# Performance work log

Hardware: AMD Instinct MI355X
Metric: run time of the kernel (lower is better)

## Reference

```python
import jax, jax.numpy as jnp
from jax import lax
import numpy as np


D_MODEL = 1024
BATCH = 4
SEQ = 8192
DEPTH = 1

HEAD_DIM = 64
N_HEADS_A = 8
N_HEADS_B = 8
DIL_PATTERNS = ((128, 1), (512, 4), (2048, 16))
BAND_BLOCK = 128
ROT_DIM = HEAD_DIM // 4
ROPE_THETA = 500000.0
NSA_GROUPS = 2
NSA_HPG = N_HEADS_B // NSA_GROUPS
CMP_LEN = 32
CMP_STRIDE = 16
CMP_HIDDEN = 4 * HEAD_DIM
SLC_BLOCK = 64
SLC_TOPK = 16
WIN = 512
Q_CHUNK = 128
D_FF = 2816
CONV_W = 3
ALPHA = (2 * DEPTH) ** 0.25
BETA = (8 * DEPTH) ** -0.25
LN_EPS = 1e-5
NEG = -1e30
MIX_WIDTH = (N_HEADS_A + N_HEADS_B) * HEAD_DIM
IN_SPLITS = (N_HEADS_A * HEAD_DIM,) * 3 + (N_HEADS_B * HEAD_DIM,) + (NSA_GROUPS * HEAD_DIM,) * 6 + (N_HEADS_B * 3,)
IN_WIDTH = sum(IN_SPLITS)


def layer_norm(x, g=None, b=None):
    xf = x.astype(jnp.float32)
    mu = jnp.mean(xf, -1, keepdims=True)
    var = jnp.mean(jnp.square(xf - mu), -1, keepdims=True)
    y = (xf - mu) * lax.rsqrt(var + LN_EPS)
    if g is not None:
        y = y * g.astype(jnp.float32) + b.astype(jnp.float32)
    return y.astype(x.dtype)


def partial_rope(t, pos):
    inv = 1.0 / (ROPE_THETA ** (jnp.arange(0, ROT_DIM, 2, dtype=jnp.float32) / ROT_DIM))
    ang = pos.astype(jnp.float32)[:, None] * inv[None, :]
    cos, sin = jnp.cos(ang), jnp.sin(ang)
    half = ROT_DIM // 2
    t1 = t[..., :half].astype(jnp.float32)
    t2 = t[..., half:ROT_DIM].astype(jnp.float32)
    rot = jnp.concatenate([t1 * cos - t2 * sin, t1 * sin + t2 * cos], -1).astype(t.dtype)
    return jnp.concatenate([rot, t[..., ROT_DIM:]], -1)


def masked_exp(s, mask, axis):
    s = jnp.where(mask, s, NEG)
    m = jnp.max(s, axis=axis, keepdims=True)
    p = jnp.where(mask, jnp.exp(s - m), 0.0)
    return p, m, jnp.sum(p, axis=axis, keepdims=True)


def band_attention(q, k, v, reach):
    L, hd = q.shape[-2], q.shape[-1]
    n = -(-L // BAND_BLOCK)
    lead = q.shape[:-2]
    padq = [(0, 0)] * len(lead) + [(0, n * BAND_BLOCK - L), (0, 0)]
    padk = [(0, 0)] * len(lead) + [(BAND_BLOCK, n * BAND_BLOCK - L), (0, 0)]
    qb = jnp.pad(q, padq).reshape(*lead, n, BAND_BLOCK, hd)

    def kv_blocks(t):
        t = jnp.pad(t, padk).reshape(*lead, n + 1, BAND_BLOCK, hd)
        return jnp.concatenate([t[..., :-1, :, :], t[..., 1:, :, :]], axis=-2)

    kb, vb = kv_blocks(k), kv_blocks(v)
    s = jnp.einsum('...nqd,...nkd->...nqk', qb, kb).astype(jnp.float32) * (hd ** -0.5)
    blk = jnp.arange(n)[:, None, None] * BAND_BLOCK
    qpos = blk + jnp.arange(BAND_BLOCK)[None, :, None]
    kpos = blk - BAND_BLOCK + jnp.arange(2 * BAND_BLOCK)[None, None, :]
    dist = qpos - kpos
    mask = (dist >= 0) & (dist <= reach) & (kpos >= 0)
    p, m, den = masked_exp(s, mask, -1)
    o = jnp.einsum('...nqk,...nkd->...nqd', p, vb) / den
    lse = (m + jnp.log(den))[..., 0]
    o = o.reshape(*lead, n * BAND_BLOCK, hd)[..., :L, :]
    lse = lse.reshape(*lead, n * BAND_BLOCK)[..., :L]
    return o, lse


def dilated_attention(q, k, v):
    B, H, S, hd = q.shape
    outs, lses = [], []
    for window, dil in DIL_PATTERNS:
        L = -(-S // dil)

        def by_residue(t):
            t = jnp.pad(t, ((0, 0), (0, 0), (0, L * dil - S), (0, 0)))
            return t.reshape(B, H, L, dil, hd).transpose(0, 1, 3, 2, 4)

        o, lse = band_attention(by_residue(q), by_residue(k), by_residue(v), window // dil)
        outs.append(o.transpose(0, 1, 3, 2, 4).reshape(B, H, L * dil, hd)[:, :, :S])
        lses.append(lse.transpose(0, 1, 3, 2).reshape(B, H, L * dil)[:, :, :S])
    w = jax.nn.softmax(jnp.stack(lses, 0), axis=0)[..., None]
    return jnp.sum(w * jnp.stack(outs, 0), axis=0).astype(q.dtype)


def compress(t, pe, w1, w2):
    B, G, S, hd = t.shape
    n = S // CMP_STRIDE
    r = CMP_LEN // CMP_STRIDE
    chunks = t.reshape(B, G, n, CMP_STRIDE, hd)
    blocks = jnp.concatenate([chunks[:, :, j:n - r + 1 + j] for j in range(r)], axis=3)
    blocks = (blocks + pe).reshape(B, G, n - r + 1, CMP_LEN * hd)
    return jax.nn.gelu(blocks @ w1) @ w2


def nsa_attention(q, kc, vc, ks, vs, kw, vw, gate_logits, pe, w_ck1, w_ck2, w_cv1, w_cv2):
    B, Hb, S, hd = q.shape
    G, HG = NSA_GROUPS, NSA_HPG
    scale = hd ** -0.5
    qg = q.reshape(B, G, HG, S, hd)
    gates = jax.nn.sigmoid(gate_logits.astype(jnp.float32)).reshape(B, S, G, HG, 3).transpose(0, 2, 3, 1, 4)
    kcc = compress(kc, pe, w_ck1, w_ck2)
    vcc = compress(vc, pe, w_cv1, w_cv2)
    NC = kcc.shape[2]
    NS = S // SLC_BLOCK
    topk = min(SLC_TOPK, NS)
    cmp_start = jnp.arange(NC) * CMP_STRIDE
    cmp_end = cmp_start + CMP_LEN - 1
    sel_start = jnp.arange(NS) * SLC_BLOCK
    overlap = jnp.clip(jnp.minimum(cmp_start[:, None] + CMP_LEN, sel_start[None, :] + SLC_BLOCK)
                       - jnp.maximum(cmp_start[:, None], sel_start[None, :]), 0, None).astype(jnp.float32) / CMP_LEN
    ksb = ks.reshape(B, G, NS, SLC_BLOCK, hd)
    vsb = vs.reshape(B, G, NS, SLC_BLOCK, hd)
    kw_pad = jnp.pad(kw, ((0, 0), (0, 0), (WIN, 0), (0, 0)))
    vw_pad = jnp.pad(vw, ((0, 0), (0, 0), (WIN, 0), (0, 0)))
    bi = jnp.arange(B)[:, None, None, None]
    gi = jnp.arange(G)[None, :, None, None]
    blk_ids = jnp.arange(NS)
    win_off = jnp.arange(Q_CHUNK + WIN) - WIN

    def chunk(c0):
        t = c0 + jnp.arange(Q_CHUNK)
        qc = lax.dynamic_slice_in_dim(qg, c0, Q_CHUNK, axis=3)
        gc = lax.dynamic_slice_in_dim(gates, c0, Q_CHUNK, axis=3)
        s = jnp.einsum('bghqd,bgnd->bghqn', qc, kcc).astype(jnp.float32) * scale
        p, _, den = masked_exp(s, cmp_end[None, :] <= t[:, None], -1)
        p = p / jnp.where(den > 0, den, 1.0)
        o_cmp = jnp.einsum('bghqn,bgnd->bghqd', p, vcc)
        imp = jnp.einsum('bghqn,ns->bgqs', p, overlap)
        cur = (t // SLC_BLOCK)[:, None]
        forced = (blk_ids[None] == cur) | (blk_ids[None] == cur - 1) | (blk_ids[None] == 0)
        valid = blk_ids[None] * SLC_BLOCK <= t[:, None]
        score = jnp.where(forced, 1e9, jnp.where(valid, imp, -1e9))
        _, idx = lax.top_k(score, topk)
        kg = ksb[bi, gi, idx]
        vg = vsb[bi, gi, idx]
        kpos = idx[..., None] * SLC_BLOCK + jnp.arange(SLC_BLOCK)
        smask = (kpos <= t[None, None, :, None, None])[:, :, None]
        s = jnp.einsum('bghqd,bgqkld->bghqkl', qc, kg).astype(jnp.float32) * scale
        p, _, den = masked_exp(s, smask, (-2, -1))
        o_slc = jnp.einsum('bghqkl,bgqkld->bghqd', p, vg) / den[..., 0]
        kwc = lax.dynamic_slice_in_dim(kw_pad, c0, Q_CHUNK + WIN, axis=2)
        vwc = lax.dynamic_slice_in_dim(vw_pad, c0, Q_CHUNK + WIN, axis=2)
        kpos_w = c0 + win_off
        dist = t[:, None] - kpos_w[None, :]
        wmask = (dist >= 0) & (dist < WIN) & (kpos_w[None, :] >= 0)
        s = jnp.einsum('bghqd,bgkd->bghqk', qc, kwc).astype(jnp.float32) * scale
        p, _, den = masked_exp(s, wmask, -1)
        o_win = jnp.einsum('bghqk,bgkd->bghqd', p, vwc) / den
        o = gc[..., 0:1] * o_cmp + gc[..., 1:2] * o_slc + gc[..., 2:3] * o_win
        return o.astype(q.dtype)

    outs = lax.map(chunk, jnp.arange(S // Q_CHUNK) * Q_CHUNK)
    return outs.transpose(1, 0, 4, 2, 3, 5).reshape(B, S, Hb * hd)


def causal_dwconv(a, w, b):
    F = a.shape[-1]
    y = lax.conv_general_dilated(a, w[:, None, :], window_strides=(1,), padding=[(CONV_W - 1, 0)],
                                 dimension_numbers=('NWC', 'WIO', 'NWC'), feature_group_count=F)
    return y + b


def setup_inputs(seed: int = 0) -> dict:
    key = jax.random.key(seed)
    ks = jax.random.split(key, 20)
    L, D, hd, F = DEPTH, D_MODEL, HEAD_DIM, D_FF

    def n(k, shape, s):
        return jax.random.normal(k, shape, jnp.float32) * s

    return {
        'x': n(ks[0], (BATCH, SEQ, D), 1.0),
        'c': n(ks[1], (BATCH, D), 1.0),
        'w_ada': n(ks[2], (L, D, 6 * D), 0.5 * D ** -0.5),
        'b_ada': n(ks[3], (L, 6 * D), 0.01),
        'w_in': n(ks[4], (L, D, IN_WIDTH), D ** -0.5),
        'pe_cmp': n(ks[5], (L, CMP_LEN, hd), 0.02),
        'w_ck1': n(ks[6], (L, CMP_LEN * hd, CMP_HIDDEN), (CMP_LEN * hd) ** -0.5),
        'w_ck2': n(ks[7], (L, CMP_HIDDEN, hd), CMP_HIDDEN ** -0.5),
        'w_cv1': n(ks[8], (L, CMP_LEN * hd, CMP_HIDDEN), (CMP_LEN * hd) ** -0.5),
        'w_cv2': n(ks[9], (L, CMP_HIDDEN, hd), CMP_HIDDEN ** -0.5),
        'w_o': n(ks[10], (L, MIX_WIDTH, D), BETA * MIX_WIDTH ** -0.5),
        'ln1_g': 1.0 + n(ks[11], (L, D), 0.01),
        'ln1_b': n(ks[12], (L, D), 0.01),
        'w_up': n(ks[13], (L, D, 2 * F), D ** -0.5),
        'conv_w': n(ks[14], (L, CONV_W, F), CONV_W ** -0.5),
        'conv_b': n(ks[15], (L, F), 0.01),
        'w_down': n(ks[16], (L, F, D), BETA * F ** -0.5),
        'ln2_g': 1.0 + n(ks[17], (L, D), 0.01),
        'ln2_b': n(ks[18], (L, D), 0.01),
    }


def reference(x, c, w_ada, b_ada, w_in, pe_cmp, w_ck1, w_ck2, w_cv1, w_cv2, w_o, ln1_g, ln1_b,
              w_up, conv_w, conv_b, w_down, ln2_g, ln2_b):
    B, S, D = x.shape
    hd = HEAD_DIM
    pos = jnp.arange(S)
    split_at = np.cumsum(IN_SPLITS)[:-1].tolist()

    def heads(t, nh):
        return t.reshape(B, S, nh, hd).transpose(0, 2, 1, 3)

    for l in range(DEPTH):
        mod = jax.nn.silu(c) @ w_ada[l] + b_ada[l]
        sh1, sc1, g1, sh2, sc2, g2 = [m[:, None, :] for m in jnp.split(mod, 6, axis=-1)]
        u = layer_norm(x) * (1 + sc1) + sh1
        qa, ka, va, qb, kc, vc, ksl, vsl, kw, vw, gl = jnp.split(u @ w_in[l], split_at, axis=-1)
        o_a = dilated_attention(partial_rope(heads(qa, N_HEADS_A), pos),
                                partial_rope(heads(ka, N_HEADS_A), pos),
                                heads(va, N_HEADS_A))
        o_a = o_a.transpose(0, 2, 1, 3).reshape(B, S, N_HEADS_A * hd)
        o_b = nsa_attention(partial_rope(heads(qb, N_HEADS_B), pos),
                            partial_rope(heads(kc, NSA_GROUPS), pos), heads(vc, NSA_GROUPS),
                            partial_rope(heads(ksl, NSA_GROUPS), pos), heads(vsl, NSA_GROUPS),
                            partial_rope(heads(kw, NSA_GROUPS), pos), heads(vw, NSA_GROUPS),
                            gl, pe_cmp[l], w_ck1[l], w_ck2[l], w_cv1[l], w_cv2[l])
        y = jnp.concatenate([o_a, o_b], axis=-1) @ w_o[l]
        x = layer_norm(ALPHA * x + g1 * y, ln1_g[l], ln1_b[l])
        u = layer_norm(x) * (1 + sc2) + sh2
        a_gate, a_val = jnp.split(u @ w_up[l], 2, axis=-1)
        h = jax.nn.gelu(causal_dwconv(a_gate, conv_w[l], conv_b[l])) * a_val
        x = layer_norm(ALPHA * x + g2 * (h @ w_down[l]), ln2_g[l], ln2_b[l])
    return x
```

## Files before the change

### kernel.hip

```cpp
#include <hip/hip_runtime.h>
#include <hip/hip_cooperative_groups.h>
#include <cstdio>
#include <cstdint>
namespace cg = cooperative_groups;

#define LAS __attribute__((address_space(3)))
#define DI __device__ __forceinline__
typedef unsigned short bf16_t;
typedef short bf16x8 __attribute__((ext_vector_type(8)));
typedef float f32x4 __attribute__((ext_vector_type(4)));
typedef float f32x2 __attribute__((ext_vector_type(2)));
typedef float f32x16 __attribute__((ext_vector_type(16)));
typedef unsigned u32x4 __attribute__((ext_vector_type(4)));
typedef unsigned u32x2 __attribute__((ext_vector_type(2)));
typedef __bf16 bf16x2_t __attribute__((ext_vector_type(2)));

constexpr int BATCH = 4, SEQ = 8192, DM = 1024, MROWS = BATCH * SEQ, HD = 64;
constexpr int NIN = 2840, NINP = 3072, FF = 2816, NUP = 2 * FF;
constexpr int NHA = 8, NHB = 8, NG = 2;
constexpr int NCP = 512;
constexpr float ALPHA = 1.189207115002721f, LN_EPS = 1e-5f;
constexpr float C2 = 0.125f * 1.4426950408889634f;
constexpr float LN2F = 0.6931471805599453f;
constexpr float NEGBIG = -1e30f;
// ... 440 lines not shown
}
DI void fa2_pair(FA2& st, const bf16x8 (&kA)[4], const bf16x8 (&vA)[2][2], const bf16x8 (&kB)[4], const bf16x8 (&vB)[2][2], const bf16x8 (&qf)[4],
                 bool sel, bool nmA, unsigned vmA, bool nmB, unsigned vmB) {
    f32x16 sa = MFMA32(kA[0], qf[0], splat16(0.f)), sb = MFMA32(kB[0], qf[0], splat16(0.f));
    sa = MFMA32(kA[1], qf[1], sa); sb = MFMA32(kB[1], qf[1], sb);
    sa = MFMA32(kA[2], qf[2], sa); sb = MFMA32(kB[2], qf[2], sb);
    sa = MFMA32(kA[3], qf[3], sa); sb = MFMA32(kB[3], qf[3], sb);
    if (nmA) {
#pragma unroll
        for (int r = 0; r < 16; ++r) sa[r] = ((vmA >> r) & 1u) ? sa[r] : NEGBIG;
    }
    if (nmB) {
#pragma unroll
        for (int r = 0; r < 16; ++r) sb[r] = ((vmB >> r) & 1u) ? sb[r] : NEGBIG;
    }
    float r0 = fmaxf(fmaxf(sa[0], sa[1]), sa[2]), r1 = fmaxf(fmaxf(sb[0], sb[1]), sb[2]);
#pragma unroll
    for (int r = 3; r < 15; r += 2) { r0 = fmaxf(fmaxf(r0, sa[r]), sa[r + 1]); r1 = fmaxf(fmaxf(r1, sb[r]), sb[r + 1]); }
    float rm = fmaxf(fmaxf(r0, r1), fmaxf(sa[15], sb[15]));
    rm = fmaxf(rm, __shfl_xor(rm, 32));
    const bool valid = sel && (rm > -1e29f);
    const float rel = rm - st.mref;
    const bool need = valid && (rel > 8.0f || !st.inited);
    const float delta = need ? rel : 0.f;
    st.mref += delta;
    if (__builtin_expect(__any(need) != 0, 0)) {
        const float f = __builtin_amdgcn_exp2f(st.inited ? -delta : 0.f);
        asm volatile("s_nop 4\n\tv_mul_f32 %0, %0, %1" : "+v"(st.l) : "v"(f));
#pragma unroll
        for (int r = 0; r < 16; ++r) { asm volatile("v_mul_f32 %0, %0, %1" : "+v"(st.o0[r]) : "v"(f)); asm volatile("v_mul_f32 %0, %0, %1" : "+v"(st.o1[r]) : "v"(f)); }
    }
    st.inited = st.inited || valid;
    const float msub = sel ? st.mref : 1e30f;
    float ls0 = 0.f, ls1 = 0.f;
#pragma unroll
    for (int r = 0; r < 16; ++r) { sa[r] = __builtin_amdgcn_exp2f(sa[r] - msub); sb[r] = __builtin_amdgcn_exp2f(sb[r] - msub); ls0 += sa[r]; ls1 += sb[r]; }
    st.l += ls0 + ls1;
    const bf16x8 pa0 = pack8(sa, 0), pa1 = pack8(sa, 8), pb0 = pack8(sb, 0), pb1 = pack8(sb, 8);
    st.o0 = MFMA32(vA[0][0], pa0, st.o0); st.o1 = MFMA32(vA[1][0], pa0, st.o1);
    st.o0 = MFMA32(vA[0][1], pa1, st.o0); st.o1 = MFMA32(vA[1][1], pa1, st.o1);
    st.o0 = MFMA32(vB[0][0], pb0, st.o0); st.o1 = MFMA32(vB[1][0], pb0, st.o1);
    st.o0 = MFMA32(vB[0][1], pb1, st.o0); st.o1 = MFMA32(vB[1][1], pb1, st.o1);
}
DI void fa2_pair_latev(FA2& st, const bf16x8 (&kA)[4], const LAS unsigned char* vtA, const bf16x8 (&kB)[4], const LAS unsigned char* vtB, const int (&toff)[2][2][2], const bf16x8 (&qf)[4],
                 bool sel, bool nmA, unsigned vmA, bool nmB, unsigned vmB) {
    f32x16 sa = MFMA32(kA[0], qf[0], splat16(0.f)), sb = MFMA32(kB[0], qf[0], splat16(0.f));
    sa = MFMA32(kA[1], qf[1], sa); sb = MFMA32(kB[1], qf[1], sb);
    sa = MFMA32(kA[2], qf[2], sa); sb = MFMA32(kB[2], qf[2], sb);
    sa = MFMA32(kA[3], qf[3], sa); sb = MFMA32(kB[3], qf[3], sb);
    if (nmA) {
#pragma unroll
        for (int r = 0; r < 16; ++r) sa[r] = ((vmA >> r) & 1u) ? sa[r] : NEGBIG;
    }
    if (nmB) {
#pragma unroll
        for (int r = 0; r < 16; ++r) sb[r] = ((vmB >> r) & 1u) ? sb[r] : NEGBIG;
    }
    float r0 = fmaxf(fmaxf(sa[0], sa[1]), sa[2]), r1 = fmaxf(fmaxf(sb[0], sb[1]), sb[2]);
#pragma unroll
    for (int r = 3; r < 15; r += 2) { r0 = fmaxf(fmaxf(r0, sa[r]), sa[r + 1]); r1 = fmaxf(fmaxf(r1, sb[r]), sb[r + 1]); }
    float rm = fmaxf(fmaxf(r0, r1), fmaxf(sa[15], sb[15]));
    rm = fmaxf(rm, __shfl_xor(rm, 32));
    const bool valid = sel && (rm > -1e29f);
    const float rel = rm - st.mref;
    const bool need = valid && (rel > 8.0f || !st.inited);
    const float delta = need ? rel : 0.f;
    st.mref += delta;
    if (__builtin_expect(__any(need) != 0, 0)) {
        const float f = __builtin_amdgcn_exp2f(st.inited ? -delta : 0.f);
        asm volatile("s_nop 4\n\tv_mul_f32 %0, %0, %1" : "+v"(st.l) : "v"(f));
#pragma unroll
        for (int r = 0; r < 16; ++r) { asm volatile("v_mul_f32 %0, %0, %1" : "+v"(st.o0[r]) : "v"(f)); asm volatile("v_mul_f32 %0, %0, %1" : "+v"(st.o1[r]) : "v"(f)); }
    }
    st.inited = st.inited || valid;
    const float msub = sel ? st.mref : 1e30f;
    float ls0 = 0.f, ls1 = 0.f;
#pragma unroll
    for (int r = 0; r < 16; ++r) { sa[r] = __builtin_amdgcn_exp2f(sa[r] - msub); sb[r] = __builtin_amdgcn_exp2f(sb[r] - msub); ls0 += sa[r]; ls1 += sb[r]; }
    st.l += ls0 + ls1;
    const bf16x8 pa0 = pack8(sa, 0), pa1 = pack8(sa, 8), pb0 = pack8(sb, 0), pb1 = pack8(sb, 8);
    asm volatile("" ::: "memory");
    bf16x8 vA[2][2], vB[2][2];
    read_v_tr(vtA, toff, vA); read_v_tr(vtB, toff, vB);
    st.o0 = MFMA32(vA[0][0], pa0, st.o0); st.o1 = MFMA32(vA[1][0], pa0, st.o1);
    st.o0 = MFMA32(vA[0][1], pa1, st.o0); st.o1 = MFMA32(vA[1][1], pa1, st.o1);
    st.o0 = MFMA32(vB[0][0], pb0, st.o0); st.o1 = MFMA32(vB[1][0], pb0, st.o1);
    st.o0 = MFMA32(vB[0][1], pb1, st.o0); st.o1 = MFMA32(vB[1][1], pb1, st.o1);
}
DI void load_k(bf16x8 (&kf)[4], const bf16_t* krow, int hi) {
#pragma unroll
    for (int kk = 0; kk < 4; ++kk) kf[kk] = *(const bf16x8*)(krow + 16 * kk + 8 * hi);
}
DI void load_vt(bf16x8 (&vf)[2][2], const bf16_t* vt, int i32, int hi) {
#pragma unroll
    for (int db = 0; db < 2; ++db)
#pragma unroll
        for (int ks = 0; ks < 2; ++ks) vf[db][ks] = *(const bf16x8*)(vt + (32 * db + i32) * 32 + 16 * ks + 8 * hi);
}
DI void store_o(bf16_t* dst, const f32x16& o0, const f32x16& o1, float scale, int hi) {
#pragma unroll
    for (int g4 = 0; g4 < 4; ++g4) {
        u32x2 a; a.x = pk2(o0[4 * g4] * scale, o0[4 * g4 + 1] * scale); a.y = pk2(o0[4 * g4 + 2] * scale, o0[4 * g4 + 3] * scale);
        u32x2 b; b.x = pk2(o1[4 * g4] * scale, o1[4 * g4 + 1] * scale); b.y = pk2(o1[4 * g4 + 2] * scale, o1[4 * g4 + 3] * scale);
        *(u32x2*)(dst + 8 * g4 + 4 * hi) = a; *(u32x2*)(dst + 32 + 8 * g4 + 4 * hi) = b;
    }
}
template <class KAddr, class VAddr, class NeedF, class MaskF>
DI void fa2_loop(FA2& st, const bf16x8 (&qf)[4], int t_first, int t_last, KAddr kaddr, VAddr vaddr, NeedF needmask, MaskF maskf, int i32, int hi) {
    if (t_first > t_last) return;
    bf16x8 kA[4], vA[2][2], kB[4], vB[2][2], kC[4], vC[2][2];
    load_k(kA, kaddr(t_first), hi); load_vt(vA, vaddr(t_first), i32, hi);
    if (t_first + 1 <= t_last) { load_k(kB, kaddr(t_first + 1), hi); load_vt(vB, vaddr(t_first + 1), i32, hi); }
#define FA2_STAGE(KC_, VC_, KN_, VN_, tt) do { const int t__ = (tt); if (t__ <= t_last) { \
        if (t__ + 2 <= t_last) { load_k(KN_, kaddr(t__ + 2), hi); load_vt(VN_, vaddr(t__ + 2), i32, hi); } \
        const bool nm__ = needmask(t__); unsigned vm__ = 0xffffu; if (nm__) vm__ = maskf(t__); \
        fa2_step(st, KC_, VC_, qf, true, nm__, vm__); } } while (0)
#pragma unroll 1
    for (int t = t_first; t <= t_last; t += 3) {
        FA2_STAGE(kA, vA, kC, vC, t);
        FA2_STAGE(kB, vB, kA, vA, t + 1);
        FA2_STAGE(kC, vC, kB, vB, t + 2);
    }
#undef FA2_STAGE
}

DI void dilated_block_unit(unsigned char* ws, LAS unsigned char* lds, int unit) {
    int tid = threadIdx.x; asm volatile("" : "+v"(tid));
    const int lane = tid & 63, wid = __builtin_amdgcn_readfirstlane(tid >> 6), i32 = lane & 31, hi = lane >> 5;
    const int p = unit >> 10; int rem = unit & 1023; const int bh = rem >> 5; rem &= 31;
    const int d = (p == 0) ? 1 : (p == 1 ? 4 : 16); const int L = SEQ / d, ng8 = L / 256;
    const int r = rem / ng8, ib0 = 8 * (rem % ng8), ib = ib0 + wid;
    const bf16_t* Q = (const bf16_t*)(ws + WS_QA) + (size_t)bh * SEQ * HD;
    const bf16_t* K = (const bf16_t*)(ws + WS_KA) + (size_t)bh * SEQ * HD;
    const bf16_t* V = (const bf16_t*)(ws + WS_VAT) + (size_t)bh * SEQ * HD;
    {
        const bf16_t* src; size_t tstride; unsigned dstoff;
        { const int w4 = wid & 3, row = 8 * w4 + (lane >> 3), pc = lane & 7, lc = pc ^ ((row >> 1) & 7);
          src = (wid < 4 ? K : V) + (size_t)(row * d + r) * HD + lc * 8; tstride = (size_t)32 * d * HD; dstoff = (wid < 4 ? 0 : 4096) + w4 * 1024; }
#pragma unroll
        for (int j = 0; j < 12; ++j) { const int jt = ib0 - 4 + j;
            if (jt >= 0) __builtin_amdgcn_global_load_lds((const unsigned*)(src + (size_t)jt * tstride), (LAS unsigned*)(lds + j * 8192 + dstoff), 16, 0, 0); }
    }
    const int iq = 32 * ib + i32, tq = iq * d + r;
    bf16x8 qf[4];
#pragma unroll
    for (int kk = 0; kk < 4; ++kk) qf[kk] = *(const bf16x8*)(Q + (size_t)tq * HD + 16 * kk + 8 * hi);
    int koff[4], toff[2][2][2];
    { const int rho = kvmap(i32);
#pragma unroll
      for (int kk = 0; kk < 4; ++kk) koff[kk] = rho * 128 + (((2 * kk + hi) ^ ((rho >> 1) & 7)) << 4); }
    tr_offsets(lane, toff);
    asm volatile("s_waitcnt vmcnt(0)\n\ts_barrier" ::: "memory");
    FA2 st; fa2_init(st);
#pragma unroll 1
    for (int jj = 0; jj < 5; ++jj) {
        const int jt = ib - 4 + jj;
        if (jt < 0) continue;
        const LAS unsigned char* stg = lds + (wid + jj) * 8192;
        bf16x8 kf[4], vf[2][2];
#pragma unroll
        for (int kk = 0; kk < 4; ++kk) kf[kk] = *(const LAS bf16x8*)(stg + koff[kk]);
        read_v_tr(stg + 4096, toff, vf);
        const bool nm = (jj == 0 || jj == 4);
        unsigned vm = 0xffffu;
        if (nm) { vm = 0;
#pragma unroll
            for (int rr = 0; rr < 16; ++rr) { const int ik = 32 * jt + kvl_of(rr, hi); vm |= ((ik <= iq) && (iq - ik <= 128)) ? (1u << rr) : 0u; } }
        fa2_step(st, kf, vf, qf, true, nm, vm);
    }
    const float l = st.l + __shfl_xor(st.l, 32);
    const int b = bh >> 3, h = bh & 7;
    const size_t tok = (size_t)b * SEQ + tq;
    store_o((bf16_t*)(ws + WS_OP) + ((size_t)p * MROWS + tok) * 512 + h * HD, st.o0, st.o1, 1.0f / l, hi);
    if (hi == 0) ((float*)(ws + WS_LSE))[((size_t)p * MROWS + tok) * 8 + h] = LN2F * (st.mref + __log2f(l));
    asm volatile("s_waitcnt lgkmcnt(0)\n\ts_barrier" ::: "memory");
}

constexpr int NSA_RING = 0, NSA_NS = 16, NSA_D = 8, NSA_UW = 140 * 1024;
DI void nsa_unit(unsigned char* ws, LAS unsigned char* lds, int unit) {
    int tid = threadIdx.x; asm volatile("" : "+v"(tid));
    const int lane = tid & 63, wid = __builtin_amdgcn_readfirstlane(tid >> 6), i32 = lane & 31, hi = lane >> 5;
    const int qt = 127 - (unit >> 3), bg = unit & 7, b = bg >> 1, g = bg & 1;
    LAS float* impA = (LAS float*)lds; LAS float* impC = impA + 64 * 128; LAS unsigned short* sel16 = (LAS unsigned short*)(impC + 64 * 128);
    const int ql = 8 * wid + (i32 >> 2), hh = i32 & 3, t = 64 * qt + ql, head = g * 4 + hh;
    bf16x8 qf[4];
    { const bf16_t* Q = (const bf16_t*)(ws + WS_QB) + ((size_t)(b * NHB + head) * SEQ + t) * HD;
#pragma unroll
      for (int kk = 0; kk < 4; ++kk) qf[kk] = *(const bf16x8*)(Q + 16 * kk + 8 * hi); }
    const float* gp = (const float*)(ws + WS_GATES) + ((size_t)b * SEQ + t) * 24 + head * 3;
    const float g_cmp = gp[0], g_slc = gp[1], g_win = gp[2];
    f32x16 a0, a1;
#pragma unroll
    for (int r = 0; r < 16; ++r) { a0[r] = 0.f; a1[r] = 0.f; }
    const int t_lo_w = 64 * qt + 8 * wid, t_hi_w = t_lo_w + 7;
    const bf16_t* KCC = (const bf16_t*)(ws + WS_KCC) + (size_t)bg * NCP * HD;
    const bf16_t* VCCT = (const bf16_t*)(ws + WS_VCCT) + (size_t)bg * HD * NCP;
    const int nvis = t >= 31 ? ((t - 31) >> 4) + 1 : 0;
    const int nvis_w = t_hi_w >= 31 ? ((t_hi_w - 31) >> 4) + 1 : 0, ntile = (nvis_w + 31) >> 5;
    const int nvis_lo = t_lo_w >= 31 ? ((t_lo_w - 31) >> 4) + 1 : 0;
    float mc, invc;
    int koff[4], voff[2][2];
    { const int rho = kvmap(i32);
#pragma unroll
      for (int kk = 0; kk < 4; ++kk) koff[kk] = rho * 128 + (((2 * kk + hi) ^ ((rho >> 1) & 7)) << 4);
#pragma unroll
      for (int db = 0; db < 2; ++db)
#pragma unroll
          for (int ks = 0; ks < 2; ++ks) { const int row = 32 * db + i32; voff[db][ks] = row * 64 + (((2 * ks + hi) ^ ((row >> 2) & 3)) << 4); } }
    unsigned srcoff, dstoff;
    if (wid < 4) { const int row = 8 * wid + (lane >> 3), pc = lane & 7, lc = pc ^ ((row >> 1) & 7); srcoff = row * 64 + lc * 8; dstoff = wid * 1024; }
    else { const int v = wid - 4, row = 16 * v + (lane >> 2), pc = lane & 3, lc = pc ^ ((row >> 2) & 3); srcoff = row * 32 + lc * 8; dstoff = (wid - 4) * 1024; }
    {
        const int t_hi_b = 64 * qt + 63, nvis_b = t_hi_b >= 31 ? ((t_hi_b - 31) >> 4) + 1 : 0, ntile_b = (nvis_b + 31) >> 5;
        const bf16_t* cbase = (wid < 4 ? KCC : VCCT) + srcoff; const unsigned cdst = (wid < 4 ? 65536u : 0u) + dstoff;
#pragma unroll 1
        for (int j = 0; j < ntile_b; ++j) __builtin_amdgcn_global_load_lds((const unsigned*)(cbase + (size_t)j * 2048), (LAS unsigned*)(lds + cdst + j * 4096), 16, 0, 0);
        asm volatile("s_waitcnt vmcnt(0)\n\ts_barrier" ::: "memory");
        FA2 st; fa2_init(st);
#pragma unroll 1
        for (int jt = 0; jt < ntile; ++jt) {
            bf16x8 kf[4], vf[2][2];
#pragma unroll
            for (int kk = 0; kk < 4; ++kk) kf[kk] = *(const LAS bf16x8*)(lds + 65536 + jt * 4096 + koff[kk]);
#pragma unroll
            for (int db = 0; db < 2; ++db)
#pragma unroll
                for (int ks = 0; ks < 2; ++ks) vf[db][ks] = *(const LAS bf16x8*)(lds + jt * 4096 + voff[db][ks]);
            const bool nm = 32 * jt + 32 > nvis_lo; unsigned vm = 0xffffu;
            if (nm) { vm = 0;
#pragma unroll
                for (int rr = 0; rr < 16; ++rr) vm |= (32 * jt + kvl_of(rr, hi) < nvis) ? (1u << rr) : 0u; }
            fa2_step(st, kf, vf, qf, true, nm, vm);
        }
        const float l = st.l + __shfl_xor(st.l, 32);
        invc = l > 0.f ? 1.0f / l : 0.f; mc = st.mref;
        const float sc = g_cmp * invc;
#pragma unroll
        for (int r = 0; r < 16; ++r) { a0[r] += sc * st.o0[r]; a1[r] += sc * st.o1[r]; }
    }
    asm volatile("s_waitcnt lgkmcnt(0)\n\ts_barrier" ::: "memory");
#pragma unroll
    for (int k = 0; k < 16; ++k) { impA[(8 * wid) * 128 + lane + 64 * k] = 0.f; impC[(8 * wid) * 128 + lane + 64 * k] = 0.f; }
    {
        const f32x16 cm = splat16(-mc);
#pragma unroll 1
        for (int jt = 0; jt < ntile; ++jt) {
            bf16x8 kf[4];
#pragma unroll
            for (int kk = 0; kk < 4; ++kk) kf[kk] = *(const LAS bf16x8*)(lds + 65536 + jt * 4096 + koff[kk]);
            f32x16 s = MFMA32(kf[0], qf[0], cm);
            s = MFMA32(kf[1], qf[1], s); s = MFMA32(kf[2], qf[2], s); s = MFMA32(kf[3], qf[3], s);
#pragma unroll
            for (int rr = 0; rr < 16; ++rr) {
                float p = (32 * jt + kvl_of(rr, hi) < nvis) ? __builtin_amdgcn_exp2f(s[rr]) * invc : 0.f;
                p += dppf<0xB1>(p); p += dppf<0x4E>(p);
                s[rr] = p;
            }
            if (hh == 0) {
#pragma unroll
                for (int grp = 0; grp < 4; ++grp) {
                    const int r0 = 4 * grp, sb = 8 * jt + 4 * (r0 >> 3) + 2 * hi + ((r0 & 7) >> 2);
                    impA[ql * 128 + sb] = s[r0] + s[r0 + 1] + s[r0 + 2] + 0.5f * s[r0 + 3];
                    impC[ql * 128 + sb] = 0.5f * s[r0 + 3];
                }
            }
        }
    }
    __syncthreads();
    {
        const int q2 = tid >> 3, part = tid & 7;
        unsigned key[16];
#pragma unroll
        for (int k = 0; k < 16; ++k) {
            const int s = 16 * part + k;
            const bool forced = (s == qt) || (s == qt - 1) || (s == 0);
            const bool valid = s <= qt;
            const float imp = impA[q2 * 128 + s] + (s > 0 ? impC[q2 * 128 + s - 1] : 0.f);
            const float scv = forced ? 1e9f : (valid ? imp : -1e9f);
            const unsigned ub = __builtin_bit_cast(unsigned, scv);
            key[k] = (ub & 0x80000000u) ? ~ub : (ub | 0x80000000u);
        }
        unsigned thr = 0u;
#pragma unroll 1
        for (int bit = 31; bit >= 0; --bit) {
            const unsigned cand = thr | (1u << bit);
            int c = 0;
#pragma unroll
            for (int k = 0; k < 16; ++k) c += (key[k] >= cand) ? 1 : 0;
            c = sum8(c);
            if (c >= 16) thr = cand;
        }
        int ngt = 0, neq = 0;
#pragma unroll
        for (int k = 0; k < 16; ++k) { ngt += (key[k] > thr) ? 1 : 0; neq += (key[k] == thr) ? 1 : 0; }
        int tg = sum8(ngt);
        int incl = neq;
        { int v = __shfl_up(incl, 1); if (part >= 1) incl += v; v = __shfl_up(incl, 2); if (part >= 2) incl += v; v = __shfl_up(incl, 4); if (part >= 4) incl += v; }
        int eq_before = incl - neq;
        const int quota = 16 - tg;
        unsigned bits = 0;
#pragma unroll
        for (int k = 0; k < 16; ++k) {
            bool take = key[k] > thr;
            if (key[k] == thr) { take = eq_before < quota; ++eq_before; }
            bits |= (take && (16 * part + k) <= qt) ? (1u << k) : 0u;
        }
        sel16[q2 * 8 + part] = (unsigned short)bits;
    }
    __syncthreads();
    {
        const LAS unsigned* selw = (const LAS unsigned*)sel16 + ql * 4;
        const unsigned s0 = selw[0], s1 = selw[1], s2 = selw[2], s3 = selw[3];
        __syncthreads();
        const bf16_t* KS = (const bf16_t*)(ws + WS_KS) + (size_t)bg * SEQ * HD;
        const bf16_t* VST = (const bf16_t*)(ws + WS_VST) + (size_t)bg * SEQ * HD;
        const bf16_t* KW = (const bf16_t*)(ws + WS_KW) + (size_t)bg * SEQ * HD;
        const bf16_t* VWT = (const bf16_t*)(ws + WS_VWT) + (size_t)bg * SEQ * HD;
        const int T_s = 2 * qt + 2;
        const int w_lo = (64 * qt - 512 < 0 ? 0 : 64 * qt - 512) >> 5, T_w = 2 * qt + 2 - w_lo, T = T_s + T_w;
        unsigned rsrc, rdst;
        { const int w4 = wid & 3, row = 8 * w4 + (lane >> 3), pc = lane & 7, lc = pc ^ ((row >> 1) & 7); rsrc = row * 64 + lc * 8; rdst = (wid < 4 ? 0u : 4096u) + w4 * 1024; }
// ... 169 lines not shown
    for (int j = 0; j < 4; ++j) s += (v[j].x + v[j].y) + (v[j].z + v[j].w);
    const float mean = wave_sum(s) * (1.f / DM); float s2 = 0.f;
#pragma unroll
    for (int j = 0; j < 4; ++j) { v[j] = v[j] - mean; s2 += (v[j].x * v[j].x + v[j].y * v[j].y) + (v[j].z * v[j].z + v[j].w * v[j].w); }
    const float rstd = 1.f / sqrtf(wave_sum(s2) * (1.f / DM) + LN_EPS);
#pragma unroll
    for (int j = 0; j < 4; ++j) v[j] = v[j] * rstd;
}
DI void row_mod_store(const f32x4 (&v)[4], const float* sh, const float* sc, bf16_t* o, int lane) {
#pragma unroll
    for (int j = 0; j < 4; ++j) { const f32x4 a = *(const f32x4*)(sc + 4 * lane + 256 * j), b = *(const f32x4*)(sh + 4 * lane + 256 * j);
        const f32x4 r = v[j] * (a + 1.0f) + b; u32x2 w; w.x = pk2(r.x, r.y); w.y = pk2(r.z, r.w); *(u32x2*)(o + 4 * lane + 256 * j) = w; }
}
DI void phase1(const Args& a) {
    const int lane = threadIdx.x & 63, gw = blockIdx.x * 8 + (threadIdx.x >> 6), ngw = gridDim.x * 8;
    const float* mod = (const float*)(a.ws + WS_MOD);
    for (int m0 = gw; m0 < MROWS; m0 += 4 * ngw) {
        f32x4 v[4][4]; bool has[4]; int mr[4];
#pragma unroll
        for (int k = 0; k < 4; ++k) { const int m = m0 + k * ngw; has[k] = m < MROWS; mr[k] = has[k] ? m : m0; row_load_nt(a.in[I_X] + (size_t)mr[k] * DM, lane, v[k]); }
#pragma unroll
        for (int k = 0; k < 4; ++k) row_norm(v[k]);
#pragma unroll
        for (int k = 0; k < 4; ++k) if (has[k]) { const int b = mr[k] >> 13; row_mod_store(v[k], mod + b * 6144 + 0 * 1024, mod + b * 6144 + 1 * 1024, (bf16_t*)(a.ws + WS_U) + (size_t)mr[k] * DM, lane); }
    }
}
DI void row_load_bf16(const bf16_t* p, int lane, f32x4 (&v)[4]) {
#pragma unroll
    for (int j = 0; j < 4; ++j) { const u32x2 w = __builtin_nontemporal_load((const u32x2*)(p + 4 * lane + 256 * j));
        v[j] = (f32x4){bf2f((unsigned short)(w.x & 0xffffu)), bf2f((unsigned short)(w.x >> 16)), bf2f((unsigned short)(w.y & 0xffffu)), bf2f((unsigned short)(w.y >> 16))}; }
}
DI void phase5b(const Args& a) {
    const int lane = threadIdx.x & 63, gw = blockIdx.x * 8 + (threadIdx.x >> 6), ngw = gridDim.x * 8;
    const float* mod = (const float*)(a.ws + WS_MOD); const bf16_t* Y = (const bf16_t*)(a.ws + WS_OP);
    f32x4 gg[4], bb[4]; row_load(a.in[I_LN1G], lane, gg); row_load(a.in[I_LN1B], lane, bb);
    for (int m0 = gw; m0 < MROWS; m0 += 4 * ngw) {
        f32x4 v[4][4]; bool has[4]; int mr[4];
#pragma unroll
        for (int k = 0; k < 4; ++k) { const int m = m0 + k * ngw; has[k] = m < MROWS; mr[k] = has[k] ? m : m0; row_load_nt(a.in[I_X] + (size_t)mr[k] * DM, lane, v[k]); }
#pragma unroll
        for (int k = 0; k < 4; ++k) { f32x4 y[4], g1[4]; row_load_bf16(Y + (size_t)mr[k] * DM, lane, y); row_load(mod + (mr[k] >> 13) * 6144 + 2 * 1024, lane, g1);
#pragma unroll
            for (int j = 0; j < 4; ++j) v[k][j] = v[k][j] * ALPHA + g1[j] * y[j]; }
#pragma unroll
        for (int k = 0; k < 4; ++k) row_norm(v[k]);
#pragma unroll
        for (int k = 0; k < 4; ++k) { float* p = a.out + (size_t)mr[k] * DM;
#pragma unroll
            for (int j = 0; j < 4; ++j) { v[k][j] = v[k][j] * gg[j] + bb[j]; if (has[k]) __builtin_nontemporal_store(v[k][j], (f32x4*)(p + 4 * lane + 256 * j)); } }
#pragma unroll
        for (int k = 0; k < 4; ++k) row_norm(v[k]);
#pragma unroll
        for (int k = 0; k < 4; ++k) if (has[k]) { const int b = mr[k] >> 13; row_mod_store(v[k], mod + b * 6144 + 3 * 1024, mod + b * 6144 + 4 * 1024, (bf16_t*)(a.ws + WS_U) + (size_t)mr[k] * DM, lane); }
    }
}
DI void phase7b(const Args& a) {
    const int lane = threadIdx.x & 63, gw = blockIdx.x * 8 + (threadIdx.x >> 6), ngw = gridDim.x * 8;
    const float* mod = (const float*)(a.ws + WS_MOD); const bf16_t* Z = (const bf16_t*)(a.ws + WS_U);
    f32x4 gg[4], bb[4]; row_load(a.in[I_LN2G], lane, gg); row_load(a.in[I_LN2B], lane, bb);
    for (int m0 = gw; m0 < MROWS; m0 += 4 * ngw) {
        f32x4 v[4][4]; bool has[4]; int mr[4];
#pragma unroll
        for (int k = 0; k < 4; ++k) { const int m = m0 + k * ngw; has[k] = m < MROWS; mr[k] = has[k] ? m : m0; row_load_nt(a.out + (size_t)mr[k] * DM, lane, v[k]); }
#pragma unroll
        for (int k = 0; k < 4; ++k) { f32x4 y[4], g2[4]; row_load_bf16(Z + (size_t)mr[k] * DM, lane, y); row_load(mod + (mr[k] >> 13) * 6144 + 5 * 1024, lane, g2);
#pragma unroll
            for (int j = 0; j < 4; ++j) v[k][j] = v[k][j] * ALPHA + g2[j] * y[j]; }
#pragma unroll
        for (int k = 0; k < 4; ++k) row_norm(v[k]);
#pragma unroll
        for (int k = 0; k < 4; ++k) if (has[k]) { float* p = a.out + (size_t)mr[k] * DM;
#pragma unroll
            for (int j = 0; j < 4; ++j) __builtin_nontemporal_store(v[k][j] * gg[j] + bb[j], (f32x4*)(p + 4 * lane + 256 * j)); }
    }
}

DI void compress_unit(const Args& a, LAS unsigned char* lds, int cu) {
    unsigned char* ws = a.ws;
    const int z = cu >> 4, pm = cu & 15;
    bf16_t* HID = (bf16_t*)(ws + WS_HID) + (size_t)z * 4096 * 256;
    {
        pg8::Gemm g{(const bf16_t*)(ws + (z ? WS_VC : WS_KC)), (const bf16_t*)(ws + WS_WC1) + (size_t)z * 256 * 2048, 4096, 256, 2048, 1024};
        pg8::OneUnit S{pm};
        EpiHid E{HID, (const float*)(ws + WS_CB) + z * 256};
        pg8::gemm_phase<EpiHid, pg8::OneUnit>(lds, g, S, E);
    }
    __threadfence(); __syncthreads();
    const int tid = threadIdx.x, lane = tid & 63, wid = tid >> 6, i32 = lane & 31, hi = lane >> 5;
    const int row = pm * 256 + wid * 32 + i32;
    const bf16_t* W2T = (const bf16_t*)(ws + WS_W2C) + (size_t)z * 64 * 256;
    f32x16 o0, o1;
#pragma unroll
    for (int r = 0; r < 16; ++r) { o0[r] = 0.f; o1[r] = 0.f; }
#pragma unroll 4
    for (int ks = 0; ks < 16; ++ks) {
        const bf16x8 bf = *(const bf16x8*)(HID + (size_t)row * 256 + 16 * ks + 8 * hi);
        const bf16x8 w0 = *(const bf16x8*)(W2T + (size_t)i32 * 256 + 16 * ks + 8 * hi);
        const bf16x8 w1 = *(const bf16x8*)(W2T + (size_t)(32 + i32) * 256 + 16 * ks + 8 * hi);
        o0 = MFMA32(w0, bf, o0); o1 = MFMA32(w1, bf, o1);
    }
    const int bg = row >> 9, n = row & 511;
    if (z == 0) {
        store_o((bf16_t*)(ws + WS_KCC) + ((size_t)bg * NCP + n) * HD, o0, o1, 1.0f, hi);
    } else {
        bf16_t* vt = (bf16_t*)(ws + WS_VCCT) + (size_t)bg * HD * NCP + (size_t)(n >> 5) * 2048 + (n & 31);
#pragma unroll
        for (int r = 0; r < 16; ++r) { const int d = (r & 3) + 8 * (r >> 2) + 4 * hi; vt[d * 32] = (bf16_t)f2bf(o0[r]); vt[(32 + d) * 32] = (bf16_t)f2bf(o1[r]); }
    }
    __syncthreads();
}

DI void phase3(const Args& a, LAS unsigned char* lds, int cidx = 0) {
    for (int cu = blockIdx.x; cu < 32; cu += gridDim.x) compress_unit(a, lds, cu);
    unsigned* ctr = (unsigned*)(a.ws + WS_CTR) + cidx;
    LAS unsigned* uw = (LAS unsigned*)(lds + 100 * 1024);
    if (threadIdx.x == 0) uw[0] = atomicAdd(ctr, 1u);
    __syncthreads();
    for (;;) {
        const unsigned u = uw[0];
        __syncthreads();
        if (u >= 3072u) break;
        if (threadIdx.x == 0) uw[0] = atomicAdd(ctr, 1u);
        dilated_block_unit(a.ws, lds, (int)u);
    }
}

DI void phase4(const Args& a, LAS unsigned char* lds, int cidx = 1) {
    unsigned* ctr = (unsigned*)(a.ws + WS_CTR) + cidx;
    LAS unsigned* uw = (LAS unsigned*)(lds + NSA_UW);
    if (gridDim.x == 256) {
        const int bg = blockIdx.x & 7, j = blockIdx.x >> 3;
#pragma unroll 1
        for (int i = 0; i < 4; ++i) {
            const int qt = (i == 0) ? 127 - j : (i == 1) ? 64 + j : (i == 2) ? 63 - j : j;
            nsa_unit(a.ws, lds, (127 - qt) * 8 + bg);
            __syncthreads();
        }
    } else
    for (;;) {
        if (threadIdx.x == 0) uw[0] = atomicAdd(ctr, 1u);
        __syncthreads();
        const unsigned u = uw[0];
        __syncthreads();
        if (u >= 1024u) break;
        nsa_unit(a.ws, lds, (int)u);
    }
    const int lane = threadIdx.x & 63, gw = blockIdx.x * 8 + (threadIdx.x >> 6), ngw = gridDim.x * 8;
    const float* LSE = (const float*)(a.ws + WS_LSE); const bf16_t* OP = (const bf16_t*)(a.ws + WS_OP); bf16_t* CAT = (bf16_t*)(a.ws + WS_CAT);
    for (int tok = gw; tok < MROWS; tok += ngw) {
        const int h = lane >> 3;
        const float l0 = LSE[(size_t)tok * 8 + h], l1 = LSE[((size_t)MROWS + tok) * 8 + h], l2 = LSE[((size_t)2 * MROWS + tok) * 8 + h];
        const float mx = fmaxf(l0, fmaxf(l1, l2));
        float w0 = __expf(l0 - mx), w1 = __expf(l1 - mx), w2 = __expf(l2 - mx); const float inv = 1.f / (w0 + w1 + w2); w0 *= inv; w1 *= inv; w2 *= inv;
        const u32x4 x0 = __builtin_nontemporal_load((const u32x4*)(OP + (size_t)tok * 512 + 8 * lane)), x1 = __builtin_nontemporal_load((const u32x4*)(OP + ((size_t)MROWS + tok) * 512 + 8 * lane)), x2 = __builtin_nontemporal_load((const u32x4*)(OP + ((size_t)2 * MROWS + tok) * 512 + 8 * lane));
        u32x4 o;
#pragma unroll
        for (int k = 0; k < 4; ++k) {
            const float lo = w0 * bf2f((unsigned short)(x0[k] & 0xffffu)) + w1 * bf2f((unsigned short)(x1[k] & 0xffffu)) + w2 * bf2f((unsigned short)(x2[k] & 0xffffu));
            const float hi = w0 * bf2f((unsigned short)(x0[k] >> 16)) + w1 * bf2f((unsigned short)(x1[k] >> 16)) + w2 * bf2f((unsigned short)(x2[k] >> 16));
            o[k] = pk2(lo, hi);
        }
        *(u32x4*)(CAT + (size_t)tok * DM + 8 * lane) = o;
    }
}

DI void phase6b(const Args& a) {
    const float* edge = (const float*)(a.ws + WS_EDGE); const float* fixg = (const float*)(a.ws + WS_FIXG); const float* fixv = (const float*)(a.ws + WS_FIXV);
    const float* cw = a.in[I_CONVW]; bf16_t* H = (bf16_t*)(a.ws + WS_H);
    const int total = 128 * 2 * FF;
    for (int idx = blockIdx.x * 512 + threadIdx.x; idx < total; idx += gridDim.x * 512) {
        const int f = idx % FF, rr = (idx / FF) & 1, pm = idx / (2 * FF);
        if ((pm & 31) == 0) continue;
        float gpre = fixg[((size_t)pm * 2 + rr) * FF + f];
        const float e0 = edge[((size_t)(pm - 1) * 2 + 0) * FF + f], e1 = edge[((size_t)(pm - 1) * 2 + 1) * FF + f];
        if (rr == 0) gpre += cw[f] * e0 + cw[FF + f] * e1; else gpre += cw[f] * e1;
        H[(size_t)(pm * 256 + rr) * FF + f] = (bf16_t)f2bf(gelu_tanh(gpre) * fixv[((size_t)pm * 2 + rr) * FF + f]);
    }
}


DI void fix_panel(const Args& a, int pm) {
    if ((pm & 31) == 0) return;
    const float* edge = (const float*)(a.ws + WS_EDGE) + (size_t)(pm - 1) * 2 * FF; const float* fixg = (const float*)(a.ws + WS_FIXG) + (size_t)pm * 2 * FF; const float* fixv = (const float*)(a.ws + WS_FIXV) + (size_t)pm * 2 * FF;
    const float* cw = a.in[I_CONVW]; bf16_t* H = (bf16_t*)(a.ws + WS_H) + (size_t)pm * 256 * FF;
    for (int f = threadIdx.x; f < FF; f += 512) {
        const float e0 = edge[f], e1 = edge[FF + f], c0 = cw[f], c1 = cw[FF + f];
        const float g0 = fixg[f] + c0 * e0 + c1 * e1, g1 = fixg[FF + f] + c0 * e1;
        H[f] = (bf16_t)f2bf(gelu_tanh(g0) * fixv[f]); H[FF + f] = (bf16_t)f2bf(gelu_tanh(g1) * fixv[FF + f]);
    }
}

#define XB_TMO      128
#define XB_XCNT(j)  (256  + 64 * (j))
#define XB_XSUB(j)  (1280 + 64 * (j))
#define XB_XGEN(j)  (2304 + 64 * (j))
#define XB_TOP      3328
#define XB_TOPGEN   3392
#define XCD_BAR_WORDS 3456
#define XB_SPIN_CAP (1u << 22)
DI unsigned xb_ld(unsigned* p)              { return __hip_atomic_load(p, __ATOMIC_RELAXED, __HIP_MEMORY_SCOPE_AGENT); }
DI unsigned xb_add(unsigned* p, unsigned v) { return __hip_atomic_fetch_add(p, v, __ATOMIC_RELAXED, __HIP_MEMORY_SCOPE_AGENT); }
DI unsigned xb_xcc_id() { return (unsigned)__builtin_amdgcn_s_getreg((3 << 11) | 20) & 0xFu; }
#define XB_SPIN(cond, bar) do { unsigned _sp = 0; while (cond) { __builtin_amdgcn_s_sleep(1); \
    if ((++_sp & 255u) == 0u) { if (xb_ld(&(bar)[XB_TMO])) break; if (_sp > XB_SPIN_CAP) { atomicAdd(&(bar)[XB_TMO], 1u); break; } } } } while (0)
struct XcdBarrier { unsigned* bar; unsigned x; volatile LAS unsigned* st; };
DI XcdBarrier xcd_barrier_post(unsigned* bar, volatile LAS unsigned* st) {
    XcdBarrier b; b.bar = bar; b.x = xb_xcc_id(); b.st = st;
    if (threadIdx.x == 0) (void)xb_add(&bar[XB_XCNT(b.x)], 1u);
    return b;
}
DI void xcd_barrier_complete(unsigned* bar, unsigned x, unsigned& nloc, unsigned& nx) {
    const unsigned G = gridDim.x * gridDim.y * gridDim.z;
    unsigned sum, cnt, mine, sp = 0u;
    for (;;) {
        sum = 0u; cnt = 0u; mine = 0u;
#pragma unroll
        for (unsigned j = 0; j < 16; ++j) { const unsigned c = xb_ld(&bar[XB_XCNT(j)]); sum += c; cnt += (c > 0u) ? 1u : 0u; mine = (j == x) ? c : mine; }
        if (sum == G) break;
        __builtin_amdgcn_s_sleep(1);
        if ((++sp & 255u) == 0u) { if (xb_ld(&bar[XB_TMO])) break; if (sp > XB_SPIN_CAP) { atomicAdd(&bar[XB_TMO], 1u); break; } }
    }
    nloc = mine > 0u ? mine : 1u; nx = cnt > 0u ? cnt : 1u;
}
DI void xcd_barrier(const XcdBarrier& b) {
    asm volatile("s_waitcnt vmcnt(0)" ::: "memory");
    __syncthreads();
    if (threadIdx.x == 0) {
        unsigned* bar = b.bar;
        __builtin_amdgcn_s_waitcnt(0);
        unsigned nloc = b.st[0], nx = b.st[1];
        if (nloc == 0u) { xcd_barrier_complete(bar, b.x, nloc, nx); b.st[0] = nloc; b.st[1] = nx; }
        const unsigned old = xb_add(&bar[XB_XSUB(b.x)], 1u);
        const unsigned gen = old / nloc;
        if (old + 1u == (gen + 1u) * nloc) {
            __builtin_amdgcn_fence(__ATOMIC_RELEASE, "agent");
            asm volatile("s_waitcnt vmcnt(0)" ::: "memory");
            const unsigned og = xb_add(&bar[XB_TOP], 1u);
            const unsigned tg = og / nx;
            if (og + 1u == (tg + 1u) * nx) xb_add(&bar[XB_TOPGEN], 1u);
            else XB_SPIN(xb_ld(&bar[XB_TOPGEN]) == tg, bar);
            __builtin_amdgcn_fence(__ATOMIC_ACQUIRE, "agent");
            xb_add(&bar[XB_XGEN(b.x)], 1u);
            asm volatile("s_waitcnt vmcnt(0)" ::: "memory");
        } else {
            XB_SPIN(xb_ld(&bar[XB_XGEN(b.x)]) == gen, bar);
            __builtin_amdgcn_fence(__ATOMIC_ACQUIRE, "agent");
            asm volatile("s_waitcnt vmcnt(0)" ::: "memory");
        }
    }
    __syncthreads();
}

constexpr int LDS_BYTES = 147456;
constexpr int XCH_OFF = 131072;

__global__ void __launch_bounds__(512, 2) mega_fwd(Args a) {
    extern __shared__ __attribute__((aligned(16))) unsigned char lds_raw[];
    LAS unsigned char* lds = (LAS unsigned char*)lds_raw;
    cg::grid_group grid = cg::this_grid();
    if (threadIdx.x < 16) ((LAS unsigned*)(lds + LDS_BYTES - 64))[threadIdx.x] = 0u;
    __syncthreads();
    unsigned char* ws = a.ws;
    const int G = gridDim.x, bx = blockIdx.x;
    const float* mod = (const float*)(ws + WS_MOD);

#ifndef PH_MASK
#define PH_MASK 0xFFFF
#endif
#ifndef REP_P2
#define REP_P2 1
#endif
#ifndef REP_P5
#define REP_P5 1
#endif
#ifndef REP_P6
#define REP_P6 1
#endif
#define PH(k) if (PH_MASK & (1 << (k)))
    PH(0) phase0(a, lds);
#ifdef PROBE_DUP0
    __syncthreads(); phase0(a, lds);
#endif
    grid.sync();
    const XcdBarrier xbar = xcd_barrier_post((unsigned*)(ws + WS_BAR), (volatile LAS unsigned*)(lds + LDS_BYTES - 64));
#ifdef PROBE_SYNC10
    for (int i = 0; i < 10; ++i) xcd_barrier(xbar);
#endif
#ifdef PROBE_DUP6
    PROBE_DUP6_BODY
#endif
    PH(1) phase1(a);
    xcd_barrier(xbar);
    for (int rep = 0; rep < REP_P2; ++rep) {
        pg8::Gemm g{(const bf16_t*)(ws + WS_U), (const bf16_t*)(ws + WS_WIN), MROWS, NINP, DM, DM};
        pg8::StaticOrder S; S.init(MROWS, NINP, G, bx);
        EpiIn E{ws, (const float*)(ws + WS_ROPE)};
        pg8::gemm_phase<EpiIn, pg8::StaticOrder>(lds, g, S, E);
    }
    xcd_barrier(xbar);
    PH(3) phase3(a, lds);
    xcd_barrier(xbar);
#ifdef PROBE_DUP3
    phase3(a, lds, 3);
    xcd_barrier(xbar);
#endif
    PH(4) phase4(a, lds);
    xcd_barrier(xbar);
#ifdef PROBE_DUP4
    phase4(a, lds, 2);
    xcd_barrier(xbar);
#endif
    for (int rep = 0; rep < REP_P5; ++rep) {
        pg8::Gemm g{(const bf16_t*)(ws + WS_CAT), (const bf16_t*)(ws + WS_WO), MROWS, DM, DM, DM};
        pg8::StaticOrder S; S.init(MROWS, DM, G, bx);
        EpiPlain E{(bf16_t*)(ws + WS_OP), DM};
        pg8::gemm_phase<EpiPlain, pg8::StaticOrder>(lds, g, S, E);
    }
    xcd_barrier(xbar);
    PH(6) phase5b(a);
    xcd_barrier(xbar);
    for (int rep = 0; rep < REP_P6; ++rep) {
        pg8::Gemm g{(const bf16_t*)(ws + WS_U), (const bf16_t*)(ws + WS_WUP), MROWS, NUP, DM, DM};
        pg8::StaticOrder S; S.init(MROWS, NUP, G, bx);
        EpiUp E{(bf16_t*)(ws + WS_H), a.in[I_CONVW], a.in[I_CONVB], (float*)(ws + WS_EDGE), (float*)(ws + WS_FIXG), (float*)(ws + WS_FIXV), (LAS float*)(lds + XCH_OFF)};
        pg8::gemm_phase<EpiUp, pg8::StaticOrder>(lds, g, S, E);
    }
    xcd_barrier(xbar);
    PH(9) {
        pg8::Gemm g{(const bf16_t*)(ws + WS_H), (const bf16_t*)(ws + WS_WDN), MROWS, DM, FF, FF};
        pg8::StaticOrder S; S.init(MROWS, DM, G, bx);
        { pg8::Unit fu; int lastpm = -1;
          for (int i = 0; S.next(i, fu); ++i) if (fu.pm != lastpm) { fix_panel(a, fu.pm); lastpm = fu.pm; }
          asm volatile("s_waitcnt vmcnt(0)" ::: "memory"); __syncthreads(); }
        EpiPlain E{(bf16_t*)(ws + WS_U), DM};
        pg8::gemm_phase<EpiPlain, pg8::StaticOrder>(lds, g, S, E);
    }
    xcd_barrier(xbar);
    PH(10) phase7b(a);
}

extern "C" void kernel_launch(void* const* d_in, const int* in_sizes, int n_in, void* d_out, int out_size, void* d_ws, size_t ws_size, hipStream_t stream) {
    static int grid = 0;
    if (grid == 0) {
        if (n_in != 19 || out_size != MROWS * DM || ws_size < WS_END) { fprintf(stderr, "kernel_launch: unexpected shapes (n_in %d out %d ws %zu)\n", n_in, out_size, ws_size); grid = -1; return; }
        int dev = 0, cus = 0, per_cu = 0;
        (void)hipGetDevice(&dev);
        (void)hipDeviceGetAttribute(&cus, hipDeviceAttributeMultiprocessorCount, dev);
        if (hipFuncSetAttribute((const void*)mega_fwd, hipFuncAttributeMaxDynamicSharedMemorySize, LDS_BYTES) != hipSuccess) { fprintf(stderr, "kernel_launch: hipFuncSetAttribute failed\n"); grid = -1; return; }
        if (hipOccupancyMaxActiveBlocksPerMultiprocessor(&per_cu, (const void*)mega_fwd, 512, LDS_BYTES) != hipSuccess || per_cu < 1) { fprintf(stderr, "kernel_launch: occupancy query failed (%d)\n", per_cu); per_cu = 1; }
        (void)hipGetLastError();
        grid = cus * per_cu;
    }
    if (grid < 0) return;
    Args a{};
    for (int i = 0; i < 19; ++i) a.in[i] = (const float*)d_in[i];
    a.out = (float*)d_out; a.ws = (unsigned char*)d_ws;
    void* args[] = {&a};
    hipError_t e = hipLaunchCooperativeKernel((const void*)mega_fwd, dim3(grid), dim3(512), args, LDS_BYTES, stream);
    if (e != hipSuccess) fprintf(stderr, "cooperative launch failed: %s (grid %d)\n", hipGetErrorString(e), grid);
}
```

Baseline: 1.710 ms.

## Pair attention tiles, restore separate conv-fix phase, drop nontemporal loads

The dilated-attention inner loop now handles two KV tiles per iteration through a paired step that reads V late, and it starts at the first valid tile instead of skipping negative ones. The per-panel conv boundary fixup that ran at the start of the down-projection GEMM is replaced by a separate phase6b pass behind its own grid barrier. The combine phase switches from nontemporal to ordinary loads. The aim is more instruction-level parallelism in attention and simpler GEMM entry, at the cost of one extra grid barrier and a separate pass over the boundary rows.

```diff
diff --git a/kernel.hip b/kernel.hip
--- a/kernel.hip
+++ b/kernel.hip
@@ -616,21 +616,29 @@
     tr_offsets(lane, toff);
     asm volatile("s_waitcnt vmcnt(0)\n\ts_barrier" ::: "memory");
     FA2 st; fa2_init(st);
+    auto tile_mask = [&](int jj2, int jt2) -> unsigned { unsigned vm = 0xffffu;
+        if (jj2 == 0 || jj2 == 4) { vm = 0;
+#pragma unroll
+            for (int rr = 0; rr < 16; ++rr) { const int ik = 32 * jt2 + kvl_of(rr, hi); vm |= ((ik <= iq) && (iq - ik <= 128)) ? (1u << rr) : 0u; } }
+        return vm; };
+    int jj = (ib - 4 < 0) ? 4 - ib : 0;
 #pragma unroll 1
-    for (int jj = 0; jj < 5; ++jj) {
+    for (; jj + 1 < 5; jj += 2) {
+        const LAS unsigned char* sA = lds + (wid + jj) * 8192; const LAS unsigned char* sB = sA + 8192;
+        bf16x8 kA[4], kB[4];
+#pragma unroll
+        for (int kk = 0; kk < 4; ++kk) { kA[kk] = *(const LAS bf16x8*)(sA + koff[kk]); kB[kk] = *(const LAS bf16x8*)(sB + koff[kk]); }
+        const unsigned vmA = tile_mask(jj, ib - 4 + jj), vmB = tile_mask(jj + 1, ib - 3 + jj);
+        fa2_pair_latev(st, kA, sA + 4096, kB, sB + 4096, toff, qf, true, jj == 0, vmA, jj + 1 == 4, vmB);
+    }
+    if (jj < 5) {
         const int jt = ib - 4 + jj;
-        if (jt < 0) continue;
         const LAS unsigned char* stg = lds + (wid + jj) * 8192;
         bf16x8 kf[4], vf[2][2];
 #pragma unroll
         for (int kk = 0; kk < 4; ++kk) kf[kk] = *(const LAS bf16x8*)(stg + koff[kk]);
         read_v_tr(stg + 4096, toff, vf);
-        const bool nm = (jj == 0 || jj == 4);
-        unsigned vm = 0xffffu;
-        if (nm) { vm = 0;
-#pragma unroll
-            for (int rr = 0; rr < 16; ++rr) { const int ik = 32 * jt + kvl_of(rr, hi); vm |= ((ik <= iq) && (iq - ik <= 128)) ? (1u << rr) : 0u; } }
-        fa2_step(st, kf, vf, qf, true, nm, vm);
+        fa2_step(st, kf, vf, qf, true, (jj == 0 || jj == 4), tile_mask(jj, jt));
     }
     const float l = st.l + __shfl_xor(st.l, 32);
     const int b = bh >> 3, h = bh & 7;
@@ -1106,7 +1114,7 @@
         const float l0 = LSE[(size_t)tok * 8 + h], l1 = LSE[((size_t)MROWS + tok) * 8 + h], l2 = LSE[((size_t)2 * MROWS + tok) * 8 + h];
         const float mx = fmaxf(l0, fmaxf(l1, l2));
         float w0 = __expf(l0 - mx), w1 = __expf(l1 - mx), w2 = __expf(l2 - mx); const float inv = 1.f / (w0 + w1 + w2); w0 *= inv; w1 *= inv; w2 *= inv;
-        const u32x4 x0 = __builtin_nontemporal_load((const u32x4*)(OP + (size_t)tok * 512 + 8 * lane)), x1 = __builtin_nontemporal_load((const u32x4*)(OP + ((size_t)MROWS + tok) * 512 + 8 * lane)), x2 = __builtin_nontemporal_load((const u32x4*)(OP + ((size_t)2 * MROWS + tok) * 512 + 8 * lane));
+        const u32x4 x0 = *(const u32x4*)(OP + (size_t)tok * 512 + 8 * lane), x1 = *(const u32x4*)(OP + ((size_t)MROWS + tok) * 512 + 8 * lane), x2 = *(const u32x4*)(OP + ((size_t)2 * MROWS + tok) * 512 + 8 * lane);
         u32x4 o;
 #pragma unroll
         for (int k = 0; k < 4; ++k) {
@@ -1132,17 +1140,6 @@
     }
 }
 
-
-DI void fix_panel(const Args& a, int pm) {
-    if ((pm & 31) == 0) return;
-    const float* edge = (const float*)(a.ws + WS_EDGE) + (size_t)(pm - 1) * 2 * FF; const float* fixg = (const float*)(a.ws + WS_FIXG) + (size_t)pm * 2 * FF; const float* fixv = (const float*)(a.ws + WS_FIXV) + (size_t)pm * 2 * FF;
-    const float* cw = a.in[I_CONVW]; bf16_t* H = (bf16_t*)(a.ws + WS_H) + (size_t)pm * 256 * FF;
-    for (int f = threadIdx.x; f < FF; f += 512) {
-        const float e0 = edge[f], e1 = edge[FF + f], c0 = cw[f], c1 = cw[FF + f];
-        const float g0 = fixg[f] + c0 * e0 + c1 * e1, g1 = fixg[FF + f] + c0 * e1;
-        H[f] = (bf16_t)f2bf(gelu_tanh(g0) * fixv[f]); H[FF + f] = (bf16_t)f2bf(gelu_tanh(g1) * fixv[FF + f]);
-    }
-}
 
 #define XB_TMO      128
 #define XB_XCNT(j)  (256  + 64 * (j))
@@ -1280,12 +1277,11 @@
         pg8::gemm_phase<EpiUp, pg8::StaticOrder>(lds, g, S, E);
     }
     xcd_barrier(xbar);
+    PH(8) phase6b(a);
+    xcd_barrier(xbar);
     PH(9) {
         pg8::Gemm g{(const bf16_t*)(ws + WS_H), (const bf16_t*)(ws + WS_WDN), MROWS, DM, FF, FF};
         pg8::StaticOrder S; S.init(MROWS, DM, G, bx);
-        { pg8::Unit fu; int lastpm = -1;
-          for (int i = 0; S.next(i, fu); ++i) if (fu.pm != lastpm) { fix_panel(a, fu.pm); lastpm = fu.pm; }
-          asm volatile("s_waitcnt vmcnt(0)" ::: "memory"); __syncthreads(); }
         EpiPlain E{(bf16_t*)(ws + WS_U), DM};
         pg8::gemm_phase<EpiPlain, pg8::StaticOrder>(lds, g, S, E);
     }
```

Measured after the change: 1.696 ms. No clear change (-0.8%).
